# Performance work log

Hardware: AMD Instinct MI355X
Metric: run time of the kernel (lower is better)

## Reference

```python
import math
import jax, jax.numpy as jnp
from jax import lax
import numpy as np

D_MODEL = 1024
BATCH = 2
SEQ = 16384
DEPTH = 2

GRID_W = 64
CTX_LEN = 256
HEAD_DIM = 64
N_MIXERS = 4
N_HEADS = D_MODEL // HEAD_DIM
GROUP_HEADS = N_HEADS // N_MIXERS
GROUP_W = GROUP_HEADS * HEAD_DIM
D_MIX = N_MIXERS * GROUP_W
CHUNK = 64
DN_CONV = 3
NA_KH = 8
NA_KW = 16
DF_HEAD_DIM = HEAD_DIM // 2
Q_BLOCK = 128
ROPE_BASE = 10000.0
D_FF = 2816
FFN_CONV = 3
EPS = 1e-6
DN_W = 4 * GROUP_W + 4 * GROUP_HEADS
NA_W = 3 * GROUP_W
DF_W = 3 * GROUP_W
HG_W = 5 * GROUP_W
P_IN = DN_W + NA_W + DF_W + HG_W


def _split(x, sizes, axis=-1):
    return jnp.split(x, np.cumsum(sizes)[:-1].tolist(), axis=axis)


def _rmsnorm(x, w):
    xf = x.astype(jnp.float32)
    y = xf * lax.rsqrt(jnp.mean(jnp.square(xf), axis=-1, keepdims=True) + EPS)
    return (y * w.astype(jnp.float32)).astype(x.dtype)


def _l2norm(x):
    xf = x.astype(jnp.float32)
    return (xf * lax.rsqrt(jnp.sum(jnp.square(xf), axis=-1, keepdims=True) + EPS)).astype(x.dtype)


def _dwconv(x, w):
    k, ch = w.shape
    return lax.conv_general_dilated(x, w[:, None, :].astype(x.dtype), window_strides=(1,),
                                    padding=[(k // 2, k // 2)], dimension_numbers=("NWC", "WIO", "NWC"),
                                    feature_group_count=ch)


def _heads(x, n):
    b, l, _ = x.shape
    return x.reshape(b, l, n, -1).transpose(0, 2, 1, 3)


def _merge(x):
    b, h, l, d = x.shape
    return x.transpose(0, 2, 1, 3).reshape(b, l, h * d)


def _rope_2d_tables(length, dh):
    t = jnp.arange(length)
    row = (t // GRID_W).astype(jnp.float32)
    col = (t % GRID_W).astype(jnp.float32)
    half = dh // 2
    inv = 1.0 / (ROPE_BASE ** (jnp.arange(0, half, 2, dtype=jnp.float32) / half))
    ang_r = row[:, None] * inv
    ang_c = col[:, None] * inv
    return jnp.cos(ang_r), jnp.sin(ang_r), jnp.cos(ang_c), jnp.sin(ang_c)


def _rotate(x, cos, sin):
    x1, x2 = jnp.split(x, 2, axis=-1)
    cos = cos.astype(x.dtype)
    sin = sin.astype(x.dtype)
    return jnp.concatenate([x1 * cos - x2 * sin, x2 * cos + x1 * sin], axis=-1)


def _rope_2d(x, cos_r, sin_r, cos_c, sin_c):
    xr, xc = jnp.split(x, 2, axis=-1)
    return jnp.concatenate([_rotate(xr, cos_r, sin_r), _rotate(xc, cos_c, sin_c)], axis=-1)


def _gated_delta_rule(q, k, v, beta, log_a, s0):
    f32 = jnp.float32
    b, h, length, dk = q.shape
    dv = v.shape[-1]
    n = length // CHUNK
    ch = lambda t: t.astype(f32).reshape(b, h, n, CHUNK, *t.shape[3:])
    q = ch(q) * (dk ** -0.5)
    k = ch(k)
    v = ch(v)
    beta = ch(beta)
    g = jnp.cumsum(ch(log_a), axis=-1)
    incl = jnp.tril(jnp.ones((CHUNK, CHUNK), bool))
    strict = jnp.tril(jnp.ones((CHUNK, CHUNK), bool), -1)
    gdiff = g[..., :, None] - g[..., None, :]
    decay = jnp.where(incl, jnp.exp(jnp.where(incl, gdiff, 0.0)), 0.0)
    kb = k * beta[..., None]
    a_mat = jnp.where(strict, jnp.einsum("bhncd,bhnsd->bhncs", kb, k) * decay, 0.0)
    eye = jnp.eye(CHUNK, dtype=f32)
    t_mat = lax.linalg.triangular_solve(a_mat + eye, jnp.broadcast_to(eye, a_mat.shape),
                                        left_side=True, lower=True, unit_diagonal=True)
    eg = jnp.exp(g)
    w = t_mat @ (kb * eg[..., None])
    u = t_mat @ (v * beta[..., None])
    attn = jnp.einsum("bhncd,bhnsd->bhncs", q, k) * decay
    qg = q * eg[..., None]
    kdec = k * jnp.exp(g[..., -1:] - g)[..., None]
    glast = jnp.exp(g[..., -1])

    def step(s, xs):
        qg_c, w_c, u_c, attn_c, kdec_c, gl_c = xs
        v_new = u_c - w_c @ s
        o = qg_c @ s + attn_c @ v_new
        s = s * gl_c[..., None, None] + jnp.swapaxes(kdec_c, -1, -2) @ v_new
        return s, o

    xs = tuple(jnp.moveaxis(t, 2, 0) for t in (qg, w, u, attn, kdec, glast))
    s_fin, o = lax.scan(step, s0.astype(f32), xs)
    return jnp.moveaxis(o, 0, 2).reshape(b, h, length, dv), s_fin


def _hgrn2_chunked(q, k, v, log_f, s0):
    f32 = jnp.float32
    b, h, length, dk = q.shape
    dv = v.shape[-1]
    n = length // CHUNK
    ch = lambda t: t.astype(f32).reshape(b, h, n, CHUNK, t.shape[-1])
    q = ch(q) * (dk ** -0.5)
    k = ch(k)
    v = ch(v)
    cum = jnp.cumsum(ch(log_f), axis=-2)
    qb = q * jnp.exp(cum)
    kend = k * jnp.exp(cum[..., -1:, :] - cum)
    dend = jnp.exp(cum[..., -1, :])
    incl = jnp.tril(jnp.ones((CHUNK, CHUNK), bool))[:, :, None]

    def step(s, xs):
        q_c, k_c, v_c, b_c, qb_c, ke_c, de_c = xs
        bd = b_c[..., :, None, :] - b_c[..., None, :, :]
        dec = jnp.where(incl, jnp.exp(jnp.where(incl, bd, 0.0)), 0.0)
        att = jnp.einsum("bhtd,bhsd,bhtsd->bhts", q_c, k_c, dec)
        o = qb_c @ s + att @ v_c
        s = s * de_c[..., None] + jnp.swapaxes(ke_c, -1, -2) @ v_c
        return s, o

    xs = tuple(jnp.moveaxis(t, 2, 0) for t in (q, k, v, cum, qb, kend, dend))
    s_fin, o = lax.scan(step, s0.astype(f32), xs)
    return jnp.moveaxis(o, 0, 2).reshape(b, h, length, dv), s_fin


def _flip(t, d):
    return jnp.flip(t, axis=2) if d == 1 else t


def _bidir_scan(scan_fn, ctx_dirs, lat_dirs, s0):
    o_ctx = 0.0
    o_lat = 0.0
    for d in range(2):
        oc, sc = scan_fn(*[_flip(t, d) for t in ctx_dirs[d]], s0)
        ox, _ = scan_fn(*[_flip(t, d) for t in lat_dirs[d]], sc)
        o_ctx = o_ctx + _flip(oc, d)
        o_lat = o_lat + _flip(ox, d)
    return o_lat, o_ctx


def _deltanet_mixer(p_lat, p_ctx, need_ctx, conv_w, a_log, dt_bias, norm_w):
    nh = GROUP_HEADS
    f32 = jnp.float32

    def prep(p):
        b, length, _ = p.shape
        qkv, gate, ba = _split(p, [3 * GROUP_W, GROUP_W, 4 * nh])
        q, k, v = _split(jax.nn.silu(_dwconv(qkv, conv_w)), [GROUP_W] * 3)
        q = _l2norm(_heads(q, nh))
        k = _l2norm(_heads(k, nh))
        v = _heads(v, nh)
        ba = ba.astype(f32).reshape(b, length, 4, nh).transpose(2, 0, 3, 1)
        dirs = []
        for d in range(2):
            beta = jax.nn.sigmoid(ba[d])
            log_a = -jnp.exp(a_log[d].astype(f32))[None, :, None] * jax.nn.softplus(
                ba[2 + d] + dt_bias[d].astype(f32)[None, :, None])
            dirs.append((q, k, v, beta, log_a))
        return dirs, gate

    lat_dirs, g_lat = prep(p_lat)
    ctx_dirs, g_ctx = prep(p_ctx)
    s0 = jnp.zeros((p_lat.shape[0], nh, HEAD_DIM, HEAD_DIM), jnp.float32)
    o_lat, o_ctx = _bidir_scan(_gated_delta_rule, ctx_dirs, lat_dirs, s0)
    post = lambda o, g: (_merge(_rmsnorm(o, norm_w)) * jax.nn.silu(g.astype(f32))).astype(p_lat.dtype)
    return post(o_lat, g_lat), (post(o_ctx, g_ctx) if need_ctx else None)


def _na_mixer(p_lat, p_ctx, need_ctx, rpb):
    nh = GROUP_HEADS
    d = HEAD_DIM
    scale = d ** -0.5
    q, k, v = [_heads(t, nh) for t in _split(p_lat, [GROUP_W] * 3)]
    qc, kc, vc = [_heads(t, nh) for t in _split(p_ctx, [GROUP_W] * 3)]
    b, h, length, _ = q.shape
    rows = length // GRID_W
    kh = min(NA_KH, rows)
    kw = min(NA_KW, GRID_W)
    grid = lambda t: t.reshape(b, h, rows, GRID_W, d)
    q = grid(q) * scale
    k = grid(k)
    v = grid(v)
    cols = np.arange(GRID_W)
    c_start = np.clip(cols - kw // 2, 0, GRID_W - kw)
    col_idx = c_start[:, None] + np.arange(kw)[None, :]
    col_bias_idx = col_idx - cols[:, None] + (NA_KW - 1)
    rpb_cols = rpb[:, :, col_bias_idx]

    def row_block(r):
        r_start = jnp.clip(r - kh // 2, 0, rows - kh)
        k_band = lax.dynamic_slice_in_dim(k, r_start, kh, axis=2)[:, :, :, col_idx, :]
        v_band = lax.dynamic_slice_in_dim(v, r_start, kh, axis=2)[:, :, :, col_idx, :]
        q_r = lax.dynamic_index_in_dim(q, r, axis=2, keepdims=False)
        row_bias_idx = r_start + jnp.arange(kh) - r + (NA_KH - 1)
        bias = jnp.take(rpb_cols, row_bias_idx, axis=1).transpose(0, 2, 1, 3)
        s_loc = jnp.einsum("bhwd,bhiwjd->bhwij", q_r, k_band) + bias[None]
        s_ctx = jnp.einsum("bhwd,bhmd->bhwm", q_r, kc)
        logits = jnp.concatenate([s_loc.reshape(b, h, GRID_W, kh * kw), s_ctx], axis=-1).astype(jnp.float32)
        prob = jax.nn.softmax(logits, axis=-1).astype(v.dtype)
        p_loc = prob[..., :kh * kw].reshape(b, h, GRID_W, kh, kw)
        p_ctx_r = prob[..., kh * kw:]
        return (jnp.einsum("bhwij,bhiwjd->bhwd", p_loc, v_band)
                + jnp.einsum("bhwm,bhmd->bhwd", p_ctx_r, vc))

    o = lax.map(row_block, jnp.arange(rows))
    o_lat = o.transpose(1, 0, 3, 2, 4).reshape(b, length, h * d)
    o_ctx = None
    if need_ctx:
        pc = jax.nn.softmax(jnp.einsum("bhmd,bhnd->bhmn", qc * scale, kc).astype(jnp.float32), axis=-1)
        o_ctx = _merge(jnp.einsum("bhmn,bhnd->bhmd", pc.astype(vc.dtype), vc))
    return o_lat, o_ctx


def _diff_mixer(p_lat, p_ctx, need_ctx, lam_p, norm_w, lam_init, rope):
    nh = GROUP_HEADS
    dh = DF_HEAD_DIM
    scale = dh ** -0.5

    def prep(p):
        b, length, _ = p.shape
        q, k, v = _split(p, [GROUP_W] * 3)
        q = q.reshape(b, length, nh, 2, dh).transpose(0, 2, 3, 1, 4)
        k = k.reshape(b, length, nh, 2, dh).transpose(0, 2, 3, 1, 4)
        return q, k, _heads(v, nh)

    q, k, v = prep(p_lat)
    qc, kc, vc = prep(p_ctx)
    q = _rope_2d(q, *rope) * scale
    k = _rope_2d(k, *rope)
    lp = lam_p.astype(jnp.float32)
    lam = jnp.exp(jnp.sum(lp[0] * lp[1])) - jnp.exp(jnp.sum(lp[2] * lp[3])) + lam_init

    def diff_attend(qb, kk, vv):
        s = jnp.einsum("bhjqd,bhjkd->bhjqk", qb, kk).astype(jnp.float32)
        pr = jax.nn.softmax(s, axis=-1)
        a = pr[:, :, 0] - lam * pr[:, :, 1]
        return jnp.einsum("bhqk,bhkd->bhqd", a.astype(vv.dtype), vv)

    k_all = jnp.concatenate([kc, k], axis=3)
    v_all = jnp.concatenate([vc, v], axis=2)
# ... rest of the reference not shown
```

## Files before the change

### kernel.hip

```cpp
#include <hip/hip_runtime.h>
#include <hip/hip_cooperative_groups.h>
#include <cstdio>
#include <cstdint>
#include <cmath>
namespace cg = cooperative_groups;
#define EXP_UP2 0
#define EXP_IN2 0
#define EXP_SCAN2 0
#define EXP_DF2 0

typedef unsigned short bf16_t;
typedef short bf16x8 __attribute__((ext_vector_type(8)));
typedef float f32x4 __attribute__((ext_vector_type(4)));
#define DEV __device__ __forceinline__

constexpr int R_ = 33280, LAT_ = 32768, D_ = 1024, PN_ = 3968, PIN_ = 3856, DFF_ = 2816;
constexpr int C_DNQ = 0, C_DNK = 256, C_DNV = 512, C_DNG = 768, C_DNBA = 1024, C_NAQ = 1040, C_NAK = 1296, C_NAV = 1552,
              C_DFQ = 1808, C_DFK = 2064, C_DFV = 2320, C_HGQ = 2576, C_HGI = 2832, C_HGFF = 3088, C_HGFB = 3344, C_HGG = 3600;
constexpr int LDT = 72;
constexpr float EPS_ = 1e-6f;
constexpr float LOG2E = 1.4426950408889634f;

constexpr size_t OFF_CTRL = 0;
constexpr size_t OFF_MOD = 4096;
constexpr size_t OFF_HCTX = OFF_MOD + 2 * 3 * 6144 * 4;
constexpr size_t OFF_WB = OFF_HCTX + 512 * 1024 * 4;
constexpr size_t WB_IN = 0, WB_OUT = (size_t)PN_ * 1024 * 2, WB_UP = WB_OUT + 1024 * 1024 * 2, WB_DOWN = WB_UP + (size_t)5632 * 1024 * 2,
                 WB_LAYER = WB_DOWN + (size_t)1024 * 2816 * 2;
constexpr size_t OFF_XY = OFF_WB + 2 * WB_LAYER;
constexpr size_t OFF_P = OFF_XY + (size_t)R_ * 1024 * 2;
constexpr size_t OFF_DNK = OFF_P + (size_t)R_ * PN_ * 2;
constexpr size_t SZ_CH = (size_t)2 * 520 * 4 * 64 * 64 * 2;
constexpr size_t OFF_DNW = OFF_DNK + (size_t)R_ * 256 * 2;
constexpr size_t OFF_DNUT = OFF_DNW + SZ_CH;
constexpr size_t OFF_HGATT = OFF_DNUT + SZ_CH;
constexpr size_t OFF_DNG = OFF_HGATT + SZ_CH;
constexpr size_t OFF_HGDE = OFF_DNG + (size_t)2 * 520 * 4 * 64 * 4;
constexpr size_t OFF_BAR = OFF_HGDE + (size_t)2 * 520 * 4 * 64 * 4;
constexpr size_t OFF_VTG = OFF_BAR + 16384;
constexpr size_t OFF_PART = OFF_VTG + (size_t)8 * 64 * 16640 * 2;
constexpr size_t WS_NEED = OFF_PART + (size_t)256 * 64 * 132 * 4;
static_assert(WS_NEED <= (size_t)536870912, "workspace map exceeds 512 MiB");

struct Params {
  const float *x, *c, *ctx, *c_ctx, *w_ada, *b_ada, *norm1_w, *norm2_w, *w_in, *dn_conv_w, *dn_a_log, *dn_dt_bias, *dn_norm_w, *na_rpb,
      *df_lambda, *df_norm_w, *hg_lb_raw, *hg_norm_w, *w_out, *w_up, *ffn_conv_w, *w_down, *final_norm_w;
  float* out; char* ws;
  float lam_init[2]; int debug; int pad;
};

DEV float bf2f(bf16_t h) { return __uint_as_float((unsigned)h << 16); }
typedef __bf16 bf16x2_t __attribute__((ext_vector_type(2)));
typedef float f32x2_t __attribute__((ext_vector_type(2)));
DEV unsigned pack2(float lo, float hi) { f32x2_t f = {lo, hi}; bf16x2_t b = __builtin_convertvector(f, bf16x2_t); return __builtin_bit_cast(unsigned, b); }
DEV bf16_t f2bf(float f) { return (bf16_t)(pack2(f, f) & 0xffffu); }
DEV float lo_bf(unsigned u) { return __uint_as_float(u << 16); }
DEV float hi_bf(unsigned u) { return __uint_as_float(u & 0xffff0000u); }
DEV float sigmoidf_(float x) { return __builtin_amdgcn_rcpf(1.0f + __builtin_amdgcn_exp2f(-LOG2E * x)); }
DEV float siluf_(float x) { return x * __builtin_amdgcn_rcpf(1.0f + __builtin_amdgcn_exp2f(-LOG2E * x)); }
DEV f32x4 mfma16(bf16x8 a, bf16x8 b, f32x4 c) { return __builtin_amdgcn_mfma_f32_16x16x32_bf16(a, b, c, 0, 0, 0); }

DEV int tid_opaque() { int t = threadIdx.x; asm volatile("" : "+v"(t)); return t; }
DEV int bid_opaque() { int t = blockIdx.x; asm volatile("" : "+s"(t)); return t; }
DEV int grp_of(int r) { return r < LAT_ ? (r >> 14) : 2; }
DEV bool seq_first(int r) { return r < LAT_ ? ((r & 16383) == 0) : (((r - LAT_) & 255) == 0); }
DEV bool seq_last(int r) { return r < LAT_ ? ((r & 16383) == 16383) : (((r - LAT_) & 255) == 255); }

DEV void transpose_tile(const float* __restrict__ src, bf16_t* __restrict__ dst, int K, int N, int k0, int n0, int drow0, float* lds) {
  const int tx = tid_opaque() & 63, ty = tid_opaque() >> 6;
#pragma unroll 4
  for (int i = 0; i < 16; ++i) { const int k = ty + 4 * i; lds[k * 65 + tx] = (n0 + tx < N) ? src[(size_t)(k0 + k) * N + n0 + tx] : 0.f; }
  __syncthreads();
#pragma unroll 4
  for (int i = 0; i < 16; ++i) { const int n = ty + 4 * i; dst[(size_t)(drow0 + n) * K + k0 + tx] = f2bf(lds[tx * 65 + n]); }
  __syncthreads();
}

DEV void phase0(const Params& p, char* ldsc) {
  float* lds = (float*)ldsc;
  const int tid = tid_opaque();
  if (bid_opaque() == 0) ((unsigned*)(p.ws + OFF_CTRL))[tid] = 0u;
  constexpr int T_IN = 16 * 62, T_OUT = 256, T_UP = 16 * 88, T_DOWN = 44 * 16, T_L = T_IN + T_OUT + T_UP + T_DOWN;
  const int nitems = 2 * T_L + 192;
  for (int it = bid_opaque(); it < nitems; it += gridDim.x) {
    if (it < 2 * T_L) {
      const int l = it / T_L; int t = it % T_L;
      char* wb = p.ws + OFF_WB + (size_t)l * WB_LAYER;
      if (t < T_IN) { transpose_tile(p.w_in + (size_t)l * 1024 * PIN_, (bf16_t*)(wb + WB_IN), 1024, PIN_, (t % 16) * 64, (t / 16) * 64, (t / 16) * 64, lds); continue; }
      t -= T_IN;
      if (t < T_OUT) { transpose_tile(p.w_out + (size_t)l * 1024 * 1024, (bf16_t*)(wb + WB_OUT), 1024, 1024, (t % 16) * 64, (t / 16) * 64, (t / 16) * 64, lds); continue; }
      t -= T_OUT;
      if (t < T_UP) { const int nt = t / 16; const int drow = nt < 44 ? nt * 128 : (nt - 44) * 128 + 64;
        transpose_tile(p.w_up + (size_t)l * 1024 * 5632, (bf16_t*)(wb + WB_UP), 1024, 5632, (t % 16) * 64, nt * 64, drow, lds); continue; }
      t -= T_UP;
      transpose_tile(p.w_down + (size_t)l * 2816 * 1024, (bf16_t*)(wb + WB_DOWN), 2816, 1024, (t % 44) * 64, (t / 44) * 64, (t / 44) * 64, lds);
// ... 367 lines not shown
            for (int j = 0; j < 4; ++j) a[i][j] += qe[i] * ke[j];
        }
      }
      bf16_t* ATT = (bf16_t*)(p.ws + OFF_HGATT) + ((size_t)(dir * 520 + cg) * 4 + h) * 4096;
      if (si != ti) {
#pragma unroll
        for (int i = 0; i < 4; ++i) { const int tau = ti * 4 + i;
          uint2 o; o.x = pack2(a[i][0], a[i][1]); o.y = pack2(a[i][2], a[i][3]);
          *(uint2*)(ATT + tau * 64 + si * 4) = o; }
      }
      {
        const int dtile = tid >> 4, i = (tid >> 2) & 3, j = tid & 3, tau = dtile * 4 + i, sg = dtile * 4 + j, t = dir ? 63 - tau : tau;
        float s = 0.f;
        if (sg <= tau) {
#pragma unroll 4
          for (int dd = 0; dd < 64; ++dd) s += sQ[t * 65 + dd] * sK[sg * 65 + dd] * __builtin_amdgcn_exp2f(fminf(sC[tau * 65 + dd] - sC[sg * 65 + dd], 0.f));
        }
        ATT[tau * 64 + sg] = f2bf(s);
      }
    }
    __syncthreads();
  }
}

DEV void rope_rows(const Params& p, int rb) {
  bf16_t* P = (bf16_t*)(p.ws + OFF_P);
  const int tid = tid_opaque(), r = rb * 16 + (tid >> 4), v = tid & 15;
  const int tpos = r & 16383, grow = tpos >> 6, gcol = tpos & 63;
  bf16_t* ptr = P + (size_t)r * PN_ + (v < 8 ? C_DFQ : C_DFK) + (v & 7) * 32;
  uint4 u[4];
#pragma unroll
  for (int i = 0; i < 4; ++i) u[i] = *(const uint4*)(ptr + i * 8);
  float xv[32];
#pragma unroll
  for (int i = 0; i < 4; ++i) { xv[i * 8 + 0] = lo_bf(u[i].x); xv[i * 8 + 1] = hi_bf(u[i].x); xv[i * 8 + 2] = lo_bf(u[i].y); xv[i * 8 + 3] = hi_bf(u[i].y);
    xv[i * 8 + 4] = lo_bf(u[i].z); xv[i * 8 + 5] = hi_bf(u[i].z); xv[i * 8 + 6] = lo_bf(u[i].w); xv[i * 8 + 7] = hi_bf(u[i].w); }
  const float inv[8] = {1.0f, 0.31622776601683794f, 0.1f, 0.031622776601683794f, 0.01f, 0.0031622776601683794f, 0.001f, 0.00031622776601683794f};
  float yv[32];
#pragma unroll
  for (int i = 0; i < 8; ++i) {
    float ar = (float)grow * inv[i] * 0.15915494309189535f, ac = (float)gcol * inv[i] * 0.15915494309189535f;
    ar -= floorf(ar); ac -= floorf(ac);
    const float cr = __builtin_amdgcn_cosf(ar), sr = __builtin_amdgcn_sinf(ar), cc = __builtin_amdgcn_cosf(ac), sc = __builtin_amdgcn_sinf(ac);
    yv[i] = xv[i] * cr - xv[i + 8] * sr; yv[i + 8] = xv[i + 8] * cr + xv[i] * sr;
    yv[16 + i] = xv[16 + i] * cc - xv[24 + i] * sc; yv[24 + i] = xv[24 + i] * cc + xv[16 + i] * sc;
  }
#pragma unroll
  for (int i = 0; i < 4; ++i) { uint4 o; o.x = pack2(yv[i * 8], yv[i * 8 + 1]); o.y = pack2(yv[i * 8 + 2], yv[i * 8 + 3]); o.z = pack2(yv[i * 8 + 4], yv[i * 8 + 5]); o.w = pack2(yv[i * 8 + 6], yv[i * 8 + 7]);
    *(uint4*)(ptr + i * 8) = o; }
}

DEV void vt_prep_item(const Params& p, int bh, int t, char* ldsc);
DEV void prep_phase(const Params& p, int l, char* lds) {
  const int nitems = 4160 + 2048 + 2080;
  for (int it = bid_opaque(); it < nitems; it += gridDim.x) {
    const int lo = l;
    if (it < 2080) dn_prep_item(p, lo, it >> 2, it & 3, lds);
    else if (it < 4160) hg_prep_item(p, lo, (it - 2080) >> 2, (it - 2080) & 3, lds);
    else if (it < 6208) rope_rows(p, it - 4160);
    else vt_prep_item(p, (it - 6208) / 260, (it - 6208) % 260, lds);
  }
}

DEV void post_phase(const Params& p, int l) {
  const int lane = tid_opaque() & 63, gw = bid_opaque() * 4 + (tid_opaque() >> 6), nw = gridDim.x * 4;
  bf16_t* P = (bf16_t*)(p.ws + OFF_P); bf16_t* Y = (bf16_t*)(p.ws + OFF_XY);
  {
    const float* lp = p.df_lambda + l * 128;
    float la = lane < 32 ? lp[lane] * lp[32 + lane] : 0.f, lc = lane < 32 ? lp[64 + lane] * lp[96 + lane] : 0.f;
#pragma unroll
    for (int o = 32; o > 0; o >>= 1) { la += __shfl_xor(la, o); lc += __shfl_xor(lc, o); }
    const float lam = __expf(la) - __expf(lc) + p.lam_init[l];
    const float nwv = p.df_norm_w[l * 64 + lane] * (1.0f - p.lam_init[l]);
    for (int rr = gw; rr < 128 * 64; rr += nw) {
      const int j = rr >> 6, row = rr & 63, a = 1920 + j, bb = a >> 10, hh = (a >> 8) & 3, qt = a & 255;
      const float* pa = (const float*)(p.ws + OFF_PART) + ((size_t)(2 * j) * 64 + row) * 132;
      const float* pb = pa + (size_t)64 * 132;
      const float m1 = fmaxf(pa[128], pb[128]), m2 = fmaxf(pa[130], pb[130]);
      const float wa1 = __builtin_amdgcn_exp2f(pa[128] - m1), wb1 = __builtin_amdgcn_exp2f(pb[128] - m1);
      const float wa2 = __builtin_amdgcn_exp2f(pa[130] - m2), wb2 = __builtin_amdgcn_exp2f(pb[130] - m2);
      const float L1 = pa[129] * wa1 + pb[129] * wb1, L2 = pa[131] * wa2 + pb[131] * wb2;
      const float o1 = pa[lane] * wa1 + pb[lane] * wb1, o2 = pa[64 + lane] * wa2 + pb[64 + lane] * wb2;
      const float o = o1 / L1 - lam * o2 / L2;
      float ss = o * o;
#pragma unroll
      for (int s = 32; s > 0; s >>= 1) ss += __shfl_xor(ss, s);
      const float y = o * rsqrtf(ss * (1.0f / 64.0f) + EPS_) * nwv;
      Y[(size_t)(bb * 16384 + qt * 64 + row) * 1024 + 512 + hh * 64 + lane] = f2bf(y);
    }
  }
  for (int it = gw; it < 2 * R_; it += nw) {
    const int r = it >> 1, mix = it & 1;
    const int c = lane * 4;
    uint2 uf, ub, ug;
    if (mix == 0) { uf = *(const uint2*)(P + (size_t)r * PN_ + C_DNQ + c); ub = *(const uint2*)(P + (size_t)r * PN_ + C_DNK + c); ug = *(const uint2*)(P + (size_t)r * PN_ + C_DNG + c); }
    else { uf = *(const uint2*)(P + (size_t)r * PN_ + C_HGQ + c); ub = *(const uint2*)(Y + (size_t)r * 1024 + 768 + c); ug = *(const uint2*)(P + (size_t)r * PN_ + C_HGG + c); }
    float o[4] = {lo_bf(uf.x) + lo_bf(ub.x), hi_bf(uf.x) + hi_bf(ub.x), lo_bf(uf.y) + lo_bf(ub.y), hi_bf(uf.y) + hi_bf(ub.y)};
    const float g[4] = {lo_bf(ug.x), hi_bf(ug.x), lo_bf(ug.y), hi_bf(ug.y)};
    float ss = o[0] * o[0] + o[1] * o[1] + o[2] * o[2] + o[3] * o[3];
#pragma unroll
    for (int s = 8; s > 0; s >>= 1) ss += __shfl_xor(ss, s);
    const float rs = rsqrtf(ss * (1.0f / 64.0f) + EPS_);
    const float* nw_ = (mix == 0 ? p.dn_norm_w : p.hg_norm_w) + l * 64 + (c & 63);
    float y[4];
#pragma unroll
    for (int i = 0; i < 4; ++i) y[i] = o[i] * rs * nw_[i] * siluf_(g[i]);
    uint2 ov; ov.x = pack2(y[0], y[1]); ov.y = pack2(y[2], y[3]);
    *(uint2*)(Y + (size_t)r * 1024 + (mix == 0 ? 0 : 768) + c) = ov;
  }
}

DEV bf16x8 pack8(const f32x4& a, const f32x4& b) {
  union { bf16x8 v; unsigned u[4]; } r;
  r.u[0] = pack2(a[0], a[1]); r.u[1] = pack2(a[2], a[3]); r.u[2] = pack2(b[0], b[1]); r.u[3] = pack2(b[2], b[3]);
  return r.v;
}
DEV void vt_tr_store(bf16_t* vt, int off, int key, const uint4& v) {
  vt[(off + 0) * LDT + key] = (bf16_t)(v.x & 0xffffu); vt[(off + 1) * LDT + key] = (bf16_t)(v.x >> 16);
  vt[(off + 2) * LDT + key] = (bf16_t)(v.y & 0xffffu); vt[(off + 3) * LDT + key] = (bf16_t)(v.y >> 16);
  vt[(off + 4) * LDT + key] = (bf16_t)(v.z & 0xffffu); vt[(off + 5) * LDT + key] = (bf16_t)(v.z >> 16);
  vt[(off + 6) * LDT + key] = (bf16_t)(v.w & 0xffffu); vt[(off + 7) * LDT + key] = (bf16_t)(v.w >> 16);
}
DEV void vt_prep_item(const Params& p, int bh, int t, char* ldsc) {
  bf16_t* sT = (bf16_t*)ldsc;
  const int tid = tid_opaque(), b = bh >> 2, h = bh & 3;
  const bf16_t* P = (const bf16_t*)(p.ws + OFF_P);
  const int trow = t < 4 ? LAT_ + b * 256 + t * 64 : b * 16384 + (t - 4) * 64;
  const int lkey = tid >> 3, loff = (tid & 7) * 8;
  const int lkp = lkey < 16 ? ((lkey >> 2) * 8 + (lkey & 3)) : (((lkey - 16) >> 2) * 8 + 4 + (lkey & 3));
  const uint4 v0 = *(const uint4*)(P + (size_t)(trow + lkey) * PN_ + C_DFV + h * 64 + loff);
  const uint4 v1 = *(const uint4*)(P + (size_t)(trow + lkey + 32) * PN_ + C_DFV + h * 64 + loff);
  vt_tr_store(sT, loff, lkp, v0); vt_tr_store(sT, loff, lkp + 32, v1);
  __syncthreads();
  bf16_t* dst = (bf16_t*)(p.ws + OFF_VTG) + ((size_t)bh * 64) * 16640 + (size_t)t * 64;
#pragma unroll
  for (int i = 0; i < 2; ++i) { const int dv = (tid >> 3) + 32 * i; *(uint4*)(dst + (size_t)dv * 16640 + loff) = *(const uint4*)&sT[dv * LDT + loff]; }
  __syncthreads();
}

template <int MODE>
DEV void attn_item(const Params& p, int l, int kind, int b, int h, int qt, char* ldsc, int part = -1, int pslot = 0) {
  bf16_t* Ks = (bf16_t*)ldsc;
  bf16_t* VT = Ks + 2 * 64 * LDT;
  float* sRpb = (float*)(ldsc + 4 * 64 * LDT * 2);
  const int tid = tid_opaque(), lane = tid & 63, wid = tid >> 6, fr = lane & 15, fq = lane >> 4;
  const bf16_t* P = (const bf16_t*)(p.ws + OFF_P);
  bf16_t* Y = (bf16_t*)(p.ws + OFF_XY);
  const int qcol = (MODE == 0 ? C_DFQ : C_NAQ) + h * 64, kcol = (MODE == 0 ? C_DFK : C_NAK) + h * 64, vcol = (MODE == 0 ? C_DFV : C_NAV) + h * 64;
  const int qrow0 = kind == 0 ? b * 16384 + qt * 64 : LAT_ + b * 256 + qt * 64;
  int nprim = 0, prim_row0 = 0, r_start = 0;
  if (kind == 0) { if (MODE == 0) { nprim = 256; prim_row0 = b * 16384; } else { r_start = qt - 4; r_start = r_start < 0 ? 0 : (r_start > 248 ? 248 : r_start); nprim = 8; prim_row0 = b * 16384 + r_start * 64; } }
  const int ntiles = nprim + 4, ctx_row0 = LAT_ + b * 256;
  const int t0 = part < 0 ? 0 : part * (ntiles >> 1), t1 = part < 0 ? ntiles : t0 + (ntiles >> 1);
  float lam = 0.f;
  if (MODE == 0) {
    const float* lp = p.df_lambda + l * 128;
    float a = lane < 32 ? lp[lane] * lp[32 + lane] : 0.f, c = lane < 32 ? lp[64 + lane] * lp[96 + lane] : 0.f;
#pragma unroll
    for (int o = 32; o > 0; o >>= 1) { a += __shfl_xor(a, o); c += __shfl_xor(c, o); }
    lam = __expf(a) - __expf(c) + p.lam_init[l];
  } else {
    for (int i = tid; i < 465; i += 256) sRpb[i] = p.na_rpb[(size_t)(l * 4 + h) * 465 + i];
  }
  const int qrow = qrow0 + wid * 16 + fr;
  const bf16x8 q0 = *(const bf16x8*)(P + (size_t)qrow * PN_ + qcol + fq * 8);
  const bf16x8 q1 = *(const bf16x8*)(P + (size_t)qrow * PN_ + qcol + 32 + fq * 8);
  f32x4 O1[4], O2[4];
#pragma unroll
  for (int i = 0; i < 4; ++i) { O1[i] = (f32x4){0.f, 0.f, 0.f, 0.f}; O2[i] = (f32x4){0.f, 0.f, 0.f, 0.f}; }
  float m1 = -INFINITY, m2 = -INFINITY;
  f32x4 L1 = {0.f, 0.f, 0.f, 0.f}, L2 = {0.f, 0.f, 0.f, 0.f};
  const float sc = (MODE == 0 ? 0.17677669529663687f : 0.125f) * LOG2E;
  const int lkey = tid >> 3, loff = (tid & 7) * 8;
  const bf16_t* vtg = (const bf16_t*)(p.ws + OFF_VTG) + (size_t)(b * 4 + h) * 64 * 16640;
  const int lkp = lkey < 16 ? ((lkey >> 2) * 8 + (lkey & 3)) : (((lkey - 16) >> 2) * 8 + 4 + (lkey & 3));
  uint4 rk0A, rk1A, rv0A, rv1A, rk0B, rk1B, rv0B, rv1B;
#define ATT_GLOAD(it_, S) do { const int trow_ = (it_) < nprim ? prim_row0 + (it_) * 64 : ctx_row0 + ((it_) - nprim) * 64; \
    const bf16_t* s0_ = P + (size_t)(trow_ + lkey) * PN_; const bf16_t* s1_ = P + (size_t)(trow_ + lkey + 32) * PN_; \
    rk0##S = *(const uint4*)(s0_ + kcol + loff); rk1##S = *(const uint4*)(s1_ + kcol + loff); \
    if (MODE == 0) { const int kt_ = (it_) < nprim ? 4 + (it_) : (it_) - nprim; const bf16_t* v_ = vtg + (size_t)lkey * 16640 + kt_ * 64 + loff; \
      rv0##S = *(const uint4*)(v_); rv1##S = *(const uint4*)(v_ + (size_t)32 * 16640); } \
    else { rv0##S = *(const uint4*)(s0_ + vcol + loff); rv1##S = *(const uint4*)(s1_ + vcol + loff); } } while (0)
#define ATT_LSTORE(buf_, S) do { bf16_t* ks_ = Ks + (buf_) * 64 * LDT; bf16_t* vt_ = VT + (buf_) * 64 * LDT; \
    *(uint4*)&ks_[lkey * LDT + loff] = rk0##S; *(uint4*)&ks_[(lkey + 32) * LDT + loff] = rk1##S; \
    if (MODE == 0) { *(uint4*)&vt_[lkey * LDT + loff] = rv0##S; *(uint4*)&vt_[(lkey + 32) * LDT + loff] = rv1##S; } \
    else { vt_tr_store(vt_, loff, lkp, rv0##S); vt_tr_store(vt_, loff, lkp + 32, rv1##S); } } while (0)
  ATT_GLOAD(t0, A); __builtin_amdgcn_sched_barrier(0); ATT_GLOAD(t0 + 1, B); __builtin_amdgcn_sched_barrier(0);
  for (int it0 = t0; it0 < t1; it0 += 2) {
#pragma unroll
   for (int half = 0; half < 2; ++half) {
    const int it = it0 + half, buf = half;
    if (half == 0) ATT_LSTORE(0, A); else ATT_LSTORE(1, B);
    __syncthreads();
    { const int itn = (it + 2 < t1) ? it + 2 : t1 - 1; if (half == 0) ATT_GLOAD(itn, A); else ATT_GLOAD(itn, B); }
    __builtin_amdgcn_sched_barrier(0);
    const bf16_t* ks = Ks + buf * 64 * LDT; const bf16_t* vt = VT + buf * 64 * LDT;
    f32x4 s1[4], s2[4];
#pragma unroll
    for (int kt = 0; kt < 4; ++kt) {
      const bf16x8 k0 = *(const bf16x8*)&ks[(kt * 16 + fr) * LDT + fq * 8], k1 = *(const bf16x8*)&ks[(kt * 16 + fr) * LDT + 32 + fq * 8];
      const f32x4 z = {0.f, 0.f, 0.f, 0.f};
      if (MODE == 0) { s1[kt] = mfma16(k0, q0, z); s2[kt] = mfma16(k1, q1, z); }
      else { s1[kt] = mfma16(k1, q1, mfma16(k0, q0, z)); }
    }
    float pre = sc;
    if (MODE == 1 && kind == 0 && it < nprim) {
      const int w = wid * 16 + fr; int cs = w - 8; cs = cs < 0 ? 0 : (cs > 48 ? 48 : cs);
      const float* rp = sRpb + (r_start + it - qt + 7) * 31 + 15 - w;
#pragma unroll
      for (int kt = 0; kt < 4; ++kt)
#pragma unroll
        for (int r = 0; r < 4; ++r) { const int kj = kt * 16 + fq * 4 + r; const bool ok = (kj >= cs) && (kj < cs + 16);
          s1[kt][r] = ok ? s1[kt][r] * sc + rp[ok ? kj : w] * LOG2E : -INFINITY; }
      pre = 1.0f;
    }
    {
      float lm = fmaxf(fmaxf(s1[0][0], s1[0][1]), s1[0][2]);
      lm = fmaxf(fmaxf(lm, s1[0][3]), s1[1][0]); lm = fmaxf(fmaxf(lm, s1[1][1]), s1[1][2]); lm = fmaxf(fmaxf(lm, s1[1][3]), s1[2][0]); lm = fmaxf(fmaxf(lm, s1[2][1]), s1[2][2]);
      lm = fmaxf(fmaxf(lm, s1[2][3]), s1[3][0]); lm = fmaxf(fmaxf(lm, s1[3][1]), s1[3][2]); lm = fmaxf(lm, s1[3][3]);
      lm *= pre;
      if (__any(lm > m1 + 8.0f)) {
        float mx = fmaxf(lm, __shfl_xor(lm, 16)); mx = fmaxf(mx, __shfl_xor(mx, 32));
        const float mn = fmaxf(m1, mx), al = __builtin_amdgcn_exp2f(m1 - mn); m1 = mn;
#pragma unroll
        for (int dt = 0; dt < 4; ++dt) O1[dt] = O1[dt] * al;
        L1 = L1 * al;
      }
      { const f32x2_t pv = {pre, pre}, nm = {-m1, -m1};
#pragma unroll
        for (int kt = 0; kt < 4; ++kt) {
          const f32x2_t a = __builtin_elementwise_fma((f32x2_t){s1[kt][0], s1[kt][1]}, pv, nm), b = __builtin_elementwise_fma((f32x2_t){s1[kt][2], s1[kt][3]}, pv, nm);
          s1[kt][0] = __builtin_amdgcn_exp2f(a.x); s1[kt][1] = __builtin_amdgcn_exp2f(a.y); s1[kt][2] = __builtin_amdgcn_exp2f(b.x); s1[kt][3] = __builtin_amdgcn_exp2f(b.y); } }
    }
    if (MODE == 0) {
      float lm = fmaxf(fmaxf(s2[0][0], s2[0][1]), s2[0][2]);
      lm = fmaxf(fmaxf(lm, s2[0][3]), s2[1][0]); lm = fmaxf(fmaxf(lm, s2[1][1]), s2[1][2]); lm = fmaxf(fmaxf(lm, s2[1][3]), s2[2][0]); lm = fmaxf(fmaxf(lm, s2[2][1]), s2[2][2]);
      lm = fmaxf(fmaxf(lm, s2[2][3]), s2[3][0]); lm = fmaxf(fmaxf(lm, s2[3][1]), s2[3][2]); lm = fmaxf(lm, s2[3][3]);
      lm *= sc;
      if (__any(lm > m2 + 8.0f)) {
        float mx = fmaxf(lm, __shfl_xor(lm, 16)); mx = fmaxf(mx, __shfl_xor(mx, 32));
        const float mn = fmaxf(m2, mx), al = __builtin_amdgcn_exp2f(m2 - mn); m2 = mn;
#pragma unroll
        for (int dt = 0; dt < 4; ++dt) O2[dt] = O2[dt] * al;
        L2 = L2 * al;
      }
      { const f32x2_t pv = {sc, sc}, nm = {-m2, -m2};
#pragma unroll
        for (int kt = 0; kt < 4; ++kt) {
          const f32x2_t a = __builtin_elementwise_fma((f32x2_t){s2[kt][0], s2[kt][1]}, pv, nm), b = __builtin_elementwise_fma((f32x2_t){s2[kt][2], s2[kt][3]}, pv, nm);
          s2[kt][0] = __builtin_amdgcn_exp2f(a.x); s2[kt][1] = __builtin_amdgcn_exp2f(a.y); s2[kt][2] = __builtin_amdgcn_exp2f(b.x); s2[kt][3] = __builtin_amdgcn_exp2f(b.y); } }
    }
    union { bf16x8 v; unsigned u[4]; } ones; ones.u[0] = ones.u[1] = ones.u[2] = ones.u[3] = 0x3f803f80u;
#pragma unroll
    for (int kk = 0; kk < 2; ++kk) {
      const bf16x8 pb1 = pack8(s1[2 * kk], s1[2 * kk + 1]);
      bf16x8 pb2 = pb1; if (MODE == 0) pb2 = pack8(s2[2 * kk], s2[2 * kk + 1]);
      L1 = mfma16(ones.v, pb1, L1);
      if (MODE == 0) L2 = mfma16(ones.v, pb2, L2);
#pragma unroll
      for (int dt = 0; dt < 4; ++dt) {
        const bf16x8 vfv = *(const bf16x8*)&vt[(dt * 16 + fr) * LDT + 32 * kk + fq * 8];
        O1[dt] = mfma16(vfv, pb1, O1[dt]);
        if (MODE == 0) O2[dt] = mfma16(vfv, pb2, O2[dt]);
      }
    }
   }
  }
  if (MODE == 0 && part >= 0) {
    float* pr = (float*)(p.ws + OFF_PART) + ((size_t)pslot * 64 + wid * 16 + fr) * 132;
#pragma unroll
    for (int dt = 0; dt < 4; ++dt) { *(f32x4*)(pr + dt * 16 + fq * 4) = O1[dt]; *(f32x4*)(pr + 64 + dt * 16 + fq * 4) = O2[dt]; }
    if (fq == 0) { *(f32x4*)(pr + 128) = (f32x4){m1, L1[0], m2, L2[0]}; }
    __syncthreads();
    return;
  }
  const float i1 = 1.0f / L1[0];
  float o[4][4];
  if (MODE == 0) {
    const float i2 = lam / L2[0];
    float ss = 0.f;
#pragma unroll
    for (int dt = 0; dt < 4; ++dt)
#pragma unroll
      for (int r = 0; r < 4; ++r) { o[dt][r] = O1[dt][r] * i1 - O2[dt][r] * i2; ss += o[dt][r] * o[dt][r]; }
    ss += __shfl_xor(ss, 16); ss += __shfl_xor(ss, 32);
    const float rs = rsqrtf(ss * (1.0f / 64.0f) + EPS_) * (1.0f - p.lam_init[l]);
#pragma unroll
    for (int dt = 0; dt < 4; ++dt)
#pragma unroll
      for (int r = 0; r < 4; ++r) o[dt][r] *= rs * p.df_norm_w[l * 64 + dt * 16 + fq * 4 + r];
  } else {
#pragma unroll
    for (int dt = 0; dt < 4; ++dt)
#pragma unroll
      for (int r = 0; r < 4; ++r) o[dt][r] = O1[dt][r] * i1;
  }
  bf16_t* yr = Y + (size_t)qrow * 1024 + (MODE == 0 ? 512 : 256) + h * 64 + fq * 4;
#pragma unroll
  for (int dt = 0; dt < 4; ++dt) { uint2 ov; ov.x = pack2(o[dt][0], o[dt][1]); ov.y = pack2(o[dt][2], o[dt][3]); *(uint2*)(yr + dt * 16) = ov; }
  __syncthreads();
}

struct DnIn { bf16x8 qa[2], ka[2], wa[2], qb[4][2]; uint2 ut[4]; f32x4 gr; float gc[4]; float gl; };
DEV int chain_cg(int b, int dir, int step) {
  if (step < 4) return 512 + b * 4 + (dir ? 3 - step : step);
  const int ci = step - 4; return b * 256 + (dir ? 255 - ci : ci);
}
DEV void dn_load(const Params& p, DnIn& in, int cg, int h, int dir, int wid, int fr, int fq) {
  const bf16_t* Yq = (const bf16_t*)(p.ws + OFF_XY); const bf16_t* DK = (const bf16_t*)(p.ws + OFF_DNK);
  const size_t base = ((size_t)(dir * 520 + cg) * 4 + h);
  const bf16_t* W = (const bf16_t*)(p.ws + OFF_DNW) + base * 4096; const bf16_t* UT = (const bf16_t*)(p.ws + OFF_DNUT) + base * 4096;
  const float* G = (const float*)(p.ws + OFF_DNG) + base * 64;
  const int tau = wid * 16 + fr, row = cg * 64 + (dir ? 63 - tau : tau);
#pragma unroll
  for (int ks = 0; ks < 2; ++ks) {
    in.qa[ks] = *(const bf16x8*)(Yq + (size_t)row * 1024 + h * 64 + ks * 32 + fq * 8);
    in.ka[ks] = *(const bf16x8*)(DK + (size_t)row * 256 + h * 64 + ks * 32 + fq * 8);
    in.wa[ks] = *(const bf16x8*)(W + tau * 64 + ks * 32 + fq * 8);
  }
#pragma unroll
  for (int n = 0; n < 4; ++n) {
    const int t2 = n * 16 + fr, row2 = cg * 64 + (dir ? 63 - t2 : t2);
#pragma unroll
    for (int ks = 0; ks < 2; ++ks) in.qb[n][ks] = *(const bf16x8*)(Yq + (size_t)row2 * 1024 + h * 64 + ks * 32 + fq * 8);
    in.ut[n] = *(const uint2*)(UT + (n * 16 + fr) * 64 + wid * 16 + fq * 4);
    in.gc[n] = G[n * 16 + fr];
  }
  in.gr = *(const f32x4*)(G + wid * 16 + fq * 4);
// ... 89 lines not shown
DEV void hg_stage(const HgIn& in, bf16_t* kt, bf16_t* vt, int tid) {
  const int lane = tid & 63, wid = tid >> 6, fr = lane & 15, fq = lane >> 4;
#pragma unroll
  for (int ks = 0; ks < 2; ++ks)
#pragma unroll
    for (int e = 0; e < 8; ++e) kt[(ks * 32 + fq * 8 + e) * LDT + wid * 16 + fr] = (bf16_t)in.ka[ks][e];
  vt_tr_store(vt, (tid & 7) * 8, (tid >> 3), in.v[0]); vt_tr_store(vt, (tid & 7) * 8, (tid >> 3) + 32, in.v[1]);
}
DEV void hg_scan_chain(const Params& p, int l, int chain, char* ldsc) {
  bf16_t* ST = (bf16_t*)ldsc; bf16_t* sVT = ST + 2 * 64 * LDT; bf16_t* sKT = sVT + 2 * 64 * LDT;
  const int tid = tid_opaque(), lane = tid & 63, wid = tid >> 6, fr = lane & 15, fq = lane >> 4;
  const int b = chain >> 3, h = (chain >> 1) & 3, dir = chain & 1;
  bf16_t* P = (bf16_t*)(p.ws + OFF_P); bf16_t* Y = (bf16_t*)(p.ws + OFF_XY);
  f32x4 S[4];
#pragma unroll
  for (int n = 0; n < 4; ++n) { S[n] = (f32x4){0.f, 0.f, 0.f, 0.f}; *(uint2*)&ST[(n * 16 + fr) * LDT + wid * 16 + fq * 4] = (uint2){0u, 0u}; }
  HgIn cur; hg_load(p, cur, chain_cg(b, dir, 0), h, dir, tid);
  hg_stage(cur, sKT, sVT, tid);
  __syncthreads();
  for (int step = 0; step < 260; ++step) {
    const int cg = chain_cg(b, dir, step), bufc = step & 1;
    HgIn nxt; hg_load(p, nxt, chain_cg(b, dir, step + 1 < 260 ? step + 1 : step), h, dir, tid);
    __builtin_amdgcn_sched_barrier(0);
    const bf16_t* st = ST + bufc * 64 * LDT; const bf16_t* vt = sVT + bufc * 64 * LDT; const bf16_t* kt = sKT + bufc * 64 * LDT;
    bf16_t* st2 = ST + (bufc ^ 1) * 64 * LDT;
    const f32x4 z = {0.f, 0.f, 0.f, 0.f};
#pragma unroll
    for (int n = 0; n < 4; ++n) {
      f32x4 o = z, kv = z;
#pragma unroll
      for (int ks = 0; ks < 2; ++ks) {
        const bf16x8 bs = *(const bf16x8*)&st[(n * 16 + fr) * LDT + ks * 32 + fq * 8];
        const bf16x8 bv = *(const bf16x8*)&vt[(n * 16 + fr) * LDT + ks * 32 + fq * 8];
        const bf16x8 ak = *(const bf16x8*)&kt[(wid * 16 + fr) * LDT + ks * 32 + fq * 8];
        o = mfma16(cur.qa[ks], bs, o); o = mfma16(cur.aa[ks], bv, o); kv = mfma16(ak, bv, kv);
      }
#pragma unroll
      for (int r = 0; r < 4; ++r) { const int tau = wid * 16 + fq * 4 + r, row = cg * 64 + (dir ? 63 - tau : tau);
        if (dir) Y[(size_t)row * 1024 + 768 + h * 64 + n * 16 + fr] = f2bf(o[r]); else P[(size_t)row * PN_ + C_HGQ + h * 64 + n * 16 + fr] = f2bf(o[r]);
        S[n][r] = S[n][r] * cur.de[r] + kv[r]; }
      uint2 ov; ov.x = pack2(S[n][0], S[n][1]); ov.y = pack2(S[n][2], S[n][3]);
      *(uint2*)&st2[(n * 16 + fr) * LDT + wid * 16 + fq * 4] = ov;
    }
    hg_stage(nxt, sKT + (bufc ^ 1) * 64 * LDT, sVT + (bufc ^ 1) * 64 * LDT, tid);
    __syncthreads();
    __builtin_amdgcn_sched_barrier(0);
    cur = nxt;
  }
}

DEV void mixer_phase(const Params& p, int l, char* lds) {
  __shared__ int s_item;
  unsigned* ctr = (unsigned*)(p.ws + OFF_CTRL) + l;
  const int n_scan = 32, n_df = 1920 + 256, n_na = 2048, n_ctx = (l == 0) ? 64 : 0;
  const int total = n_scan + n_df + n_na + n_ctx;
  for (;;) {
    if (tid_opaque() == 0) s_item = (int)atomicAdd(ctr, 1u);
    __syncthreads();
    const int it = s_item;
    __syncthreads();
    if (it >= total) break;
    const int lo = l;
    if (it < 16) { dn_scan_chain(p, lo, it, lds);
#if EXP_SCAN2
      __syncthreads(); dn_scan_chain(p, lo, it, lds);
#endif
    }
    else if (it < 32) hg_scan_chain(p, lo, it - 16, lds);
    else if (it < 32 + 1920) { const int a = it - 32; attn_item<0>(p, lo, 0, a >> 10, (a >> 8) & 3, a & 255, lds); }
    else if (it < 32 + n_df) { const int s = it - 32 - 1920, a = 1920 + (s >> 1); attn_item<0>(p, lo, 0, a >> 10, (a >> 8) & 3, a & 255, lds, s & 1, s); }
    else if (it < 32 + n_df + n_na) { const int a = it - 32 - n_df; attn_item<1>(p, lo, 0, a >> 10, (a >> 8) & 3, a & 255, lds); }
    else { const int a = it - 32 - n_df - n_na; const int md = a >> 5, bb = (a >> 4) & 1, hh = (a >> 2) & 3, qt = a & 3;
      if (md == 0) attn_item<0>(p, lo, 1, bb, hh, qt, lds); else attn_item<1>(p, lo, 1, bb, hh, qt, lds); }
  }
}

DEV void final_phase(const Params& p) {
  const int lane = tid_opaque() & 63, gw = bid_opaque() * 4 + (tid_opaque() >> 6), nw = gridDim.x * 4;
  for (int r = gw; r < LAT_; r += nw) {
    float4* xr = (float4*)(p.out + (size_t)r * 1024);
    float4 v[4]; float ss = 0.f;
#pragma unroll
    for (int i = 0; i < 4; ++i) { v[i] = xr[lane + 64 * i]; ss += v[i].x * v[i].x + v[i].y * v[i].y + v[i].z * v[i].z + v[i].w * v[i].w; }
#pragma unroll
    for (int o = 32; o > 0; o >>= 1) ss += __shfl_xor(ss, o);
    const float rs = rsqrtf(ss * (1.0f / 1024.0f) + EPS_);
#pragma unroll
    for (int i = 0; i < 4; ++i) { const float4 w4 = *(const float4*)(p.final_norm_w + (lane + 64 * i) * 4);
      float4 o4 = {v[i].x * rs * w4.x, v[i].y * rs * w4.y, v[i].z * rs * w4.z, v[i].w * rs * w4.w}; xr[lane + 64 * i] = o4; }
  }
}


#define XB_TMO      128
#define XB_XCNT(j)  (256  + 64 * (j))
#define XB_XSUB(j)  (1280 + 64 * (j))
#define XB_XGEN(j)  (2304 + 64 * (j))
#define XB_TOP      3328
#define XB_TOPGEN   3392
#define XB_SPIN_CAP (1u << 22)
#define LAS __attribute__((address_space(3)))
DEV unsigned xb_ld(unsigned* p)              { return __hip_atomic_load(p, __ATOMIC_RELAXED, __HIP_MEMORY_SCOPE_AGENT); }
DEV unsigned xb_add(unsigned* p, unsigned v) { return __hip_atomic_fetch_add(p, v, __ATOMIC_RELAXED, __HIP_MEMORY_SCOPE_AGENT); }
DEV unsigned xb_xcc_id() { return (unsigned)__builtin_amdgcn_s_getreg((3 << 11) | 20) & 0xFu; }
#define XB_SPIN(cond, bar) do { unsigned _sp = 0; while (cond) { __builtin_amdgcn_s_sleep(1); \
    if ((++_sp & 255u) == 0u) { if (xb_ld(&(bar)[XB_TMO])) break; if (_sp > XB_SPIN_CAP) { atomicAdd(&(bar)[XB_TMO], 1u); break; } } } } while (0)
struct XcdBarrier { unsigned* bar; unsigned x; volatile LAS unsigned* st; };
DEV XcdBarrier xcd_barrier_post(unsigned* bar, volatile LAS unsigned* st) {
  XcdBarrier b; b.bar = bar; b.x = xb_xcc_id(); b.st = st;
  if (threadIdx.x == 0) (void)xb_add(&bar[XB_XCNT(b.x)], 1u);
  return b;
}
DEV void xcd_barrier_complete(unsigned* bar, unsigned x, unsigned& nloc, unsigned& nx) {
  const unsigned G = gridDim.x * gridDim.y * gridDim.z;
  unsigned sum, cnt, mine, sp = 0u;
  for (;;) {
    sum = 0u; cnt = 0u; mine = 0u;
#pragma unroll
    for (unsigned j = 0; j < 16; ++j) { const unsigned c = xb_ld(&bar[XB_XCNT(j)]); sum += c; cnt += (c > 0u) ? 1u : 0u; mine = (j == x) ? c : mine; }
    if (sum == G) break;
    __builtin_amdgcn_s_sleep(1);
    if ((++sp & 255u) == 0u) { if (xb_ld(&bar[XB_TMO])) break; if (sp > XB_SPIN_CAP) { atomicAdd(&bar[XB_TMO], 1u); break; } }
  }
// ... 99 lines not shown
```

Before: 7.642 ms.

## Drop split-KV tail for differential attention; make prep phase dynamically scheduled

Removes the split-KV handling of the last 128 differential-attention query tiles, along with their partial-result buffer and the merge step in the post phase. Every tile is now processed whole by a single work item. The prep phase switches from static block-strided assignment to an atomic work-queue counter, so blocks pick up uneven items as they free up. This cuts the partial-buffer traffic and merge work, but the tail of the mixer phase may get longer because the last tiles are no longer split. Each prep item also pays an extra atomic and two barriers.

```diff
diff --git a/kernel.hip b/kernel.hip
--- a/kernel.hip
+++ b/kernel.hip
@@ -38,9 +38,7 @@
 constexpr size_t OFF_HGDE = OFF_DNG + (size_t)2 * 520 * 4 * 64 * 4;
 constexpr size_t OFF_BAR = OFF_HGDE + (size_t)2 * 520 * 4 * 64 * 4;
 constexpr size_t OFF_VTG = OFF_BAR + 16384;
-constexpr size_t OFF_PART = OFF_VTG + (size_t)8 * 64 * 16640 * 2;
-constexpr size_t WS_NEED = OFF_PART + (size_t)256 * 64 * 132 * 4;
-static_assert(WS_NEED <= (size_t)536870912, "workspace map exceeds 512 MiB");
+constexpr size_t WS_NEED = OFF_VTG + (size_t)8 * 64 * 16640 * 2;
 
 struct Params {
   const float *x, *c, *ctx, *c_ctx, *w_ada, *b_ada, *norm1_w, *norm2_w, *w_in, *dn_conv_w, *dn_a_log, *dn_dt_bias, *dn_norm_w, *na_rpb,
@@ -514,8 +512,15 @@
 
 DEV void vt_prep_item(const Params& p, int bh, int t, char* ldsc);
 DEV void prep_phase(const Params& p, int l, char* lds) {
+  __shared__ int s_pq;
+  unsigned* ctr = (unsigned*)(p.ws + OFF_CTRL) + 4 + l;
   const int nitems = 4160 + 2048 + 2080;
-  for (int it = bid_opaque(); it < nitems; it += gridDim.x) {
+  for (;;) {
+    if (tid_opaque() == 0) s_pq = (int)atomicAdd(ctr, 1u);
+    __syncthreads();
+    const int it = s_pq;
+    __syncthreads();
+    if (it >= nitems) break;
     const int lo = l;
     if (it < 2080) dn_prep_item(p, lo, it >> 2, it & 3, lds);
     else if (it < 4160) hg_prep_item(p, lo, (it - 2080) >> 2, (it - 2080) & 3, lds);
@@ -527,30 +532,6 @@
 DEV void post_phase(const Params& p, int l) {
   const int lane = tid_opaque() & 63, gw = bid_opaque() * 4 + (tid_opaque() >> 6), nw = gridDim.x * 4;
   bf16_t* P = (bf16_t*)(p.ws + OFF_P); bf16_t* Y = (bf16_t*)(p.ws + OFF_XY);
-  {
-    const float* lp = p.df_lambda + l * 128;
-    float la = lane < 32 ? lp[lane] * lp[32 + lane] : 0.f, lc = lane < 32 ? lp[64 + lane] * lp[96 + lane] : 0.f;
-#pragma unroll
-    for (int o = 32; o > 0; o >>= 1) { la += __shfl_xor(la, o); lc += __shfl_xor(lc, o); }
-    const float lam = __expf(la) - __expf(lc) + p.lam_init[l];
-    const float nwv = p.df_norm_w[l * 64 + lane] * (1.0f - p.lam_init[l]);
-    for (int rr = gw; rr < 128 * 64; rr += nw) {
-      const int j = rr >> 6, row = rr & 63, a = 1920 + j, bb = a >> 10, hh = (a >> 8) & 3, qt = a & 255;
-      const float* pa = (const float*)(p.ws + OFF_PART) + ((size_t)(2 * j) * 64 + row) * 132;
-      const float* pb = pa + (size_t)64 * 132;
-      const float m1 = fmaxf(pa[128], pb[128]), m2 = fmaxf(pa[130], pb[130]);
-      const float wa1 = __builtin_amdgcn_exp2f(pa[128] - m1), wb1 = __builtin_amdgcn_exp2f(pb[128] - m1);
-      const float wa2 = __builtin_amdgcn_exp2f(pa[130] - m2), wb2 = __builtin_amdgcn_exp2f(pb[130] - m2);
-      const float L1 = pa[129] * wa1 + pb[129] * wb1, L2 = pa[131] * wa2 + pb[131] * wb2;
-      const float o1 = pa[lane] * wa1 + pb[lane] * wb1, o2 = pa[64 + lane] * wa2 + pb[64 + lane] * wb2;
-      const float o = o1 / L1 - lam * o2 / L2;
-      float ss = o * o;
-#pragma unroll
-      for (int s = 32; s > 0; s >>= 1) ss += __shfl_xor(ss, s);
-      const float y = o * rsqrtf(ss * (1.0f / 64.0f) + EPS_) * nwv;
-      Y[(size_t)(bb * 16384 + qt * 64 + row) * 1024 + 512 + hh * 64 + lane] = f2bf(y);
-    }
-  }
   for (int it = gw; it < 2 * R_; it += nw) {
     const int r = it >> 1, mix = it & 1;
     const int c = lane * 4;
@@ -601,7 +582,7 @@
 }
 
 template <int MODE>
-DEV void attn_item(const Params& p, int l, int kind, int b, int h, int qt, char* ldsc, int part = -1, int pslot = 0) {
+DEV void attn_item(const Params& p, int l, int kind, int b, int h, int qt, char* ldsc) {
   bf16_t* Ks = (bf16_t*)ldsc;
   bf16_t* VT = Ks + 2 * 64 * LDT;
   float* sRpb = (float*)(ldsc + 4 * 64 * LDT * 2);
@@ -613,7 +594,6 @@
   int nprim = 0, prim_row0 = 0, r_start = 0;
   if (kind == 0) { if (MODE == 0) { nprim = 256; prim_row0 = b * 16384; } else { r_start = qt - 4; r_start = r_start < 0 ? 0 : (r_start > 248 ? 248 : r_start); nprim = 8; prim_row0 = b * 16384 + r_start * 64; } }
   const int ntiles = nprim + 4, ctx_row0 = LAT_ + b * 256;
-  const int t0 = part < 0 ? 0 : part * (ntiles >> 1), t1 = part < 0 ? ntiles : t0 + (ntiles >> 1);
   float lam = 0.f;
   if (MODE == 0) {
     const float* lp = p.df_lambda + l * 128;
@@ -647,14 +627,14 @@
     *(uint4*)&ks_[lkey * LDT + loff] = rk0##S; *(uint4*)&ks_[(lkey + 32) * LDT + loff] = rk1##S; \
     if (MODE == 0) { *(uint4*)&vt_[lkey * LDT + loff] = rv0##S; *(uint4*)&vt_[(lkey + 32) * LDT + loff] = rv1##S; } \
     else { vt_tr_store(vt_, loff, lkp, rv0##S); vt_tr_store(vt_, loff, lkp + 32, rv1##S); } } while (0)
-  ATT_GLOAD(t0, A); __builtin_amdgcn_sched_barrier(0); ATT_GLOAD(t0 + 1, B); __builtin_amdgcn_sched_barrier(0);
-  for (int it0 = t0; it0 < t1; it0 += 2) {
+  ATT_GLOAD(0, A); __builtin_amdgcn_sched_barrier(0); ATT_GLOAD(1, B); __builtin_amdgcn_sched_barrier(0);
+  for (int it0 = 0; it0 < ntiles; it0 += 2) {
 #pragma unroll
    for (int half = 0; half < 2; ++half) {
     const int it = it0 + half, buf = half;
     if (half == 0) ATT_LSTORE(0, A); else ATT_LSTORE(1, B);
     __syncthreads();
-    { const int itn = (it + 2 < t1) ? it + 2 : t1 - 1; if (half == 0) ATT_GLOAD(itn, A); else ATT_GLOAD(itn, B); }
+    { const int itn = (it + 2 < ntiles) ? it + 2 : ntiles - 1; if (half == 0) ATT_GLOAD(itn, A); else ATT_GLOAD(itn, B); }
     __builtin_amdgcn_sched_barrier(0);
     const bf16_t* ks = Ks + buf * 64 * LDT; const bf16_t* vt = VT + buf * 64 * LDT;
     f32x4 s1[4], s2[4];
@@ -728,14 +708,6 @@
     }
    }
   }
-  if (MODE == 0 && part >= 0) {
-    float* pr = (float*)(p.ws + OFF_PART) + ((size_t)pslot * 64 + wid * 16 + fr) * 132;
-#pragma unroll
-    for (int dt = 0; dt < 4; ++dt) { *(f32x4*)(pr + dt * 16 + fq * 4) = O1[dt]; *(f32x4*)(pr + 64 + dt * 16 + fq * 4) = O2[dt]; }
-    if (fq == 0) { *(f32x4*)(pr + 128) = (f32x4){m1, L1[0], m2, L2[0]}; }
-    __syncthreads();
-    return;
-  }
   const float i1 = 1.0f / L1[0];
   float o[4][4];
   if (MODE == 0) {
@@ -931,7 +903,7 @@
 DEV void mixer_phase(const Params& p, int l, char* lds) {
   __shared__ int s_item;
   unsigned* ctr = (unsigned*)(p.ws + OFF_CTRL) + l;
-  const int n_scan = 32, n_df = 1920 + 256, n_na = 2048, n_ctx = (l == 0) ? 64 : 0;
+  const int n_scan = 32, n_df = 2048 * (1 + EXP_DF2), n_na = 2048, n_ctx = (l == 0) ? 64 : 0;
   const int total = n_scan + n_df + n_na + n_ctx;
   for (;;) {
     if (tid_opaque() == 0) s_item = (int)atomicAdd(ctr, 1u);
@@ -946,8 +918,7 @@
 #endif
     }
     else if (it < 32) hg_scan_chain(p, lo, it - 16, lds);
-    else if (it < 32 + 1920) { const int a = it - 32; attn_item<0>(p, lo, 0, a >> 10, (a >> 8) & 3, a & 255, lds); }
-    else if (it < 32 + n_df) { const int s = it - 32 - 1920, a = 1920 + (s >> 1); attn_item<0>(p, lo, 0, a >> 10, (a >> 8) & 3, a & 255, lds, s & 1, s); }
+    else if (it < 32 + n_df) { const int a = (it - 32) & 2047; attn_item<0>(p, lo, 0, a >> 10, (a >> 8) & 3, a & 255, lds); }
     else if (it < 32 + n_df + n_na) { const int a = it - 32 - n_df; attn_item<1>(p, lo, 0, a >> 10, (a >> 8) & 3, a & 255, lds); }
     else { const int a = it - 32 - n_df - n_na; const int md = a >> 5, bb = (a >> 4) & 1, hh = (a >> 2) & 3, qt = a & 3;
       if (md == 0) attn_item<0>(p, lo, 1, bb, hh, qt, lds); else attn_item<1>(p, lo, 1, bb, hh, qt, lds); }
```

Result: no change. 7.572 ms (-0.9%).
